# Performance work log

Measured on AMD Instinct MI355X. Metric: run time of the kernel, lower is better.

Reference implementation:

```python
import jax
import jax.numpy as jnp
from jax import lax


D_MODEL = 4096
BATCH = 2
SEQ = 8192
DEPTH = 2

HEAD_DIM = 128
MIX_WIDTH = D_MODEL
A_HEADS = MIX_WIDTH // (2 * HEAD_DIM)
B_HEADS = MIX_WIDTH // (2 * HEAD_DIM)
A_WIDTH = A_HEADS * HEAD_DIM
B_WIDTH = B_HEADS * HEAD_DIM
HGRN_CHUNK = 64
SB_Q_BLOCK = 128
NSA_HEADS = MIX_WIDTH // HEAD_DIM
NSA_KV_HEADS = 4
NSA_GROUP = NSA_HEADS // NSA_KV_HEADS
KV_WIDTH = NSA_KV_HEADS * HEAD_DIM
CMP_LEN = 32
CMP_STRIDE = 16
SLC_LEN = 64
SLC_TOP = 16
WINDOW = 512
NSA_Q_BLOCK = 64
N_MEM = 256
XA_HEADS = 4
XA_WIDTH = XA_HEADS * HEAD_DIM
D_FF = ((8 * D_MODEL // 3 + 255) // 256) * 256
CONV_W = 3
ROPE_THETA = 10000.0
DN_ALPHA = (2 * DEPTH) ** 0.25
DN_BETA = (8 * DEPTH) ** -0.25
N_EVEN = (DEPTH + 1) // 2
N_ODD = DEPTH // 2
LN_EPS = 1e-5
RMS_EPS = 1e-6
NEG_INF = -1e30
FORCE_SCORE = 1e9


def layer_norm(x, g, b):
    xf = x.astype(jnp.float32)
    mu = jnp.mean(xf, axis=-1, keepdims=True)
    var = jnp.mean(jnp.square(xf - mu), axis=-1, keepdims=True)
    y = (xf - mu) * lax.rsqrt(var + LN_EPS) * g.astype(jnp.float32) + b.astype(jnp.float32)
    return y.astype(x.dtype)


def rope(t, pos):
    half = t.shape[-1] // 2
    inv_freq = ROPE_THETA ** (-jnp.arange(half, dtype=jnp.float32) / half)
    ang = pos.astype(jnp.float32)[:, None] * inv_freq[None, :]
    cos = jnp.cos(ang)[None, :, None, :]
    sin = jnp.sin(ang)[None, :, None, :]
    tf = t.astype(jnp.float32)
    t1, t2 = tf[..., :half], tf[..., half:]
    return jnp.concatenate([t1 * cos - t2 * sin, t2 * cos + t1 * sin], axis=-1).astype(t.dtype)


def masked_softmax(s, mask):
    s = jnp.where(mask, s, NEG_INF)
    return jnp.where(mask, jax.nn.softmax(s, axis=-1), 0.0)


def hgrn2_chunked(q, f_logit, i, lb):
    B, S, H, Dk = q.shape
    Dv = i.shape[-1]
    C = HGRN_CHUNK
    NC = S // C
    zf = f_logit.astype(jnp.float32)
    log_f = jnp.log(lb + (1.0 - lb) * jax.nn.sigmoid(zf))
    k = (1.0 - lb) * jax.nn.sigmoid(-zf)

    def chunks(t):
        return t.reshape(B, NC, C, H, t.shape[-1]).transpose(1, 0, 3, 2, 4)

    qc = chunks(q.astype(jnp.float32))
    kc = chunks(k)
    vc = chunks(i.astype(jnp.float32))
    bc = jnp.cumsum(chunks(log_f), axis=3)
    causal = jnp.tril(jnp.ones((C, C), dtype=bool))[:, :, None]

    def step(state, inp):
        q_, k_, v_, b_ = inp
        diff = b_[:, :, :, None, :] - b_[:, :, None, :, :]
        decay = jnp.exp(jnp.where(causal, diff, -jnp.inf))
        scores = jnp.einsum('bhtd,bhtsd->bhts', q_, decay * k_[:, :, None, :, :])
        o = jnp.einsum('bhts,bhsv->bhtv', scores, v_)
        o = o + jnp.einsum('bhtd,bhdv->bhtv', q_ * jnp.exp(b_), state)
        b_last = b_[:, :, -1, :]
        k_dec = k_ * jnp.exp(b_last[:, :, None, :] - b_)
        state = state * jnp.exp(b_last)[..., None] + jnp.einsum('bhsd,bhsv->bhdv', k_dec, v_)
        return state, o

    state0 = jnp.zeros((B, H, Dk, Dv), jnp.float32)
    _, o = lax.scan(step, state0, (qc, kc, vc, bc))
    return o.transpose(1, 0, 3, 2, 4).reshape(B, S, H, Dv)


def stick_breaking_attention(q, k, v):
    B, S, H, Dh = q.shape
    nb = S // SB_Q_BLOCK
    scale = Dh ** -0.5
    key_pos = jnp.arange(S)
    qb = q.reshape(B, nb, SB_Q_BLOCK, H, Dh).transpose(1, 0, 3, 2, 4)

    def block(args):
        q_blk, bi = args
        z = jnp.einsum('bhqd,bshd->bhqs', q_blk, k, preferred_element_type=jnp.float32) * scale
        t = bi * SB_Q_BLOCK + jnp.arange(SB_Q_BLOCK)
        mask = key_pos[None, :] < t[:, None]
        log_1m = jnp.where(mask, jax.nn.log_sigmoid(-z), 0.0)
        rev = lax.cumsum(log_1m, axis=3, reverse=True) - log_1m
        w = jnp.where(mask, jnp.exp(jax.nn.log_sigmoid(z) + rev), 0.0)
        return jnp.einsum('bhqs,bshd->bqhd', w.astype(v.dtype), v)

    out = lax.map(block, (qb, jnp.arange(nb)))
    return out.transpose(1, 0, 2, 3, 4).reshape(B, S, H, Dh)


def hgrn_stickbreak_mixer(h, w_in, lb, norm_w, w_out):
    B, S, _ = h.shape
    proj = h @ w_in
    cuts = [A_WIDTH, 2 * A_WIDTH, 3 * A_WIDTH, 4 * A_WIDTH, 4 * A_WIDTH + B_WIDTH, 4 * A_WIDTH + 2 * B_WIDTH]
    a_q, a_f, a_i, a_g, b_q, b_k, b_v = jnp.split(proj, cuts, axis=-1)

    def heads(t, n):
        return t.reshape(B, S, n, HEAD_DIM)

    o_a = hgrn2_chunked(heads(a_q, A_HEADS), heads(a_f, A_HEADS), heads(a_i, A_HEADS),
                        lb.reshape(A_HEADS, HEAD_DIM))
    gate = jax.nn.silu(heads(a_g, A_HEADS).astype(jnp.float32))
    o_a = o_a * lax.rsqrt(jnp.mean(jnp.square(o_a), axis=-1, keepdims=True) + RMS_EPS) \
        * norm_w.astype(jnp.float32) * gate
    o_b = stick_breaking_attention(heads(b_q, B_HEADS), heads(b_k, B_HEADS), heads(b_v, B_HEADS))
    o = jnp.concatenate([o_a.astype(h.dtype).reshape(B, S, A_WIDTH), o_b.reshape(B, S, B_WIDTH)], axis=-1)
    return o @ w_out


def compress_blocks(t, pos_emb, w1, w2, n_cmp):
    idx = jnp.arange(n_cmp)[:, None] * CMP_STRIDE + jnp.arange(CMP_LEN)[None, :]
    blocks = t[:, idx] + pos_emb[None, None, :, None, :]
    hid = jax.nn.gelu(jnp.einsum('bnlgd,lde->bnge', blocks, w1), approximate=False)
    return jnp.einsum('bnge,ef->bngf', hid, w2)


def nsa_mixer(h, w_in, cmp_pos, cmp_w1, cmp_w2, w_out, pos):
    B, S, _ = h.shape
    G, R, Dh = NSA_KV_HEADS, NSA_GROUP, HEAD_DIM
    scale = Dh ** -0.5
    proj = h @ w_in
    q_w = NSA_HEADS * Dh
    cuts = [q_w + j * KV_WIDTH for j in range(7)]
    q, kc, vc, ks, vs, kw, vw, gl = jnp.split(proj, cuts, axis=-1)
    q = q.reshape(B, S, NSA_HEADS, Dh)
    q_nope = q.reshape(B, S, G, R, Dh)
    q_rot = rope(q, pos).reshape(B, S, G, R, Dh)
    kc, vc, ks, vs, kw, vw = [t.reshape(B, S, G, Dh) for t in (kc, vc, ks, vs, kw, vw)]
    ks = rope(ks, pos)
    kw = rope(kw, pos)
    gates = jax.nn.sigmoid(gl.astype(jnp.float32)).reshape(B, S, G, R, 3)

    n_cmp = (S - CMP_LEN) // CMP_STRIDE + 1
    k_cmp = compress_blocks(kc, cmp_pos[0], cmp_w1[0], cmp_w2[0], n_cmp)
    v_cmp = compress_blocks(vc, cmp_pos[1], cmp_w1[1], cmp_w2[1], n_cmp)
    cmp_start = jnp.arange(n_cmp) * CMP_STRIDE
    cmp_end = cmp_start + CMP_LEN - 1
    n_slc = S // SLC_LEN
    n_top = min(SLC_TOP, n_slc)
    slc_start = jnp.arange(n_slc) * SLC_LEN
    overlap = ((cmp_start[:, None] < slc_start[None, :] + SLC_LEN)
               & (cmp_start[:, None] + CMP_LEN > slc_start[None, :])).astype(jnp.float32)
    k_blocks = ks.reshape(B, n_slc, SLC_LEN, G, Dh).transpose(0, 3, 1, 2, 4)
    v_blocks = vs.reshape(B, n_slc, SLC_LEN, G, Dh).transpose(0, 3, 1, 2, 4)
    b_ix = jnp.arange(B)[:, None, None, None]
    g_ix = jnp.arange(G)[None, :, None, None]
    kw_pad = jnp.pad(kw, ((0, 0), (WINDOW, 0), (0, 0), (0, 0)))
    vw_pad = jnp.pad(vw, ((0, 0), (WINDOW, 0), (0, 0), (0, 0)))
    QB = NSA_Q_BLOCK
    nb = S // QB

    def block(bi):
        q0 = bi * QB
        t = q0 + jnp.arange(QB)
        qr = lax.dynamic_slice_in_dim(q_rot, q0, QB, axis=1)
        qn = lax.dynamic_slice_in_dim(q_nope, q0, QB, axis=1)
        gt = lax.dynamic_slice_in_dim(gates, q0, QB, axis=1)
        s_c = jnp.einsum('bqgrd,bngd->bgrqn', qn, k_cmp, preferred_element_type=jnp.float32) * scale
        p_c = masked_softmax(s_c, cmp_end[None, :] <= t[:, None])
        o_c = jnp.einsum('bgrqn,bngd->bqgrd', p_c.astype(v_cmp.dtype), v_cmp)
        imp = jnp.einsum('bgrqn,nj->bgqj', p_c, overlap)
        cur = t // SLC_LEN
        j = jnp.arange(n_slc)
        forced = (j[None, :] == 0) | (j[None, :] == cur[:, None]) | (j[None, :] == cur[:, None] - 1)
        allowed = j[None, :] * SLC_LEN <= t[:, None]
        score = jnp.where(forced, FORCE_SCORE, jnp.where(allowed, imp, -1.0))
        _, idx = lax.top_k(score, n_top)
        k_sel = k_blocks[b_ix, g_ix, idx]
        v_sel = v_blocks[b_ix, g_ix, idx]
        tok = idx[..., None] * SLC_LEN + jnp.arange(SLC_LEN)
        smask = (tok <= t[None, None, :, None, None]).reshape(B, G, 1, QB, n_top * SLC_LEN)
        s_s = jnp.einsum('bqgrd,bgqkld->bgrqkl', qr, k_sel, preferred_element_type=jnp.float32) * scale
        p_s = masked_softmax(s_s.reshape(B, G, R, QB, n_top * SLC_LEN), smask)
        o_s = jnp.einsum('bgrqkl,bgqkld->bqgrd',
                         p_s.reshape(B, G, R, QB, n_top, SLC_LEN).astype(v_sel.dtype), v_sel)
        kwb = lax.dynamic_slice_in_dim(kw_pad, q0, QB + WINDOW, axis=1)
        vwb = lax.dynamic_slice_in_dim(vw_pad, q0, QB + WINDOW, axis=1)
        kp = q0 - WINDOW + jnp.arange(QB + WINDOW)
        wmask = (kp[None, :] >= 0) & (kp[None, :] <= t[:, None]) & (kp[None, :] > t[:, None] - WINDOW)
        s_w = jnp.einsum('bqgrd,bkgd->bgrqk', qr, kwb, preferred_element_type=jnp.float32) * scale
        p_w = masked_softmax(s_w, wmask)
        o_w = jnp.einsum('bgrqk,bkgd->bqgrd', p_w.astype(vwb.dtype), vwb)
        out = gt[..., 0:1] * o_c + gt[..., 1:2] * o_s + gt[..., 2:3] * o_w
        return out.astype(h.dtype)

    o = lax.map(block, jnp.arange(nb))
    o = o.transpose(1, 0, 2, 3, 4, 5).reshape(B, S, NSA_HEADS * Dh)
    return o @ w_out


def memory_cross_attention(h, mem, w_q, w_kv, w_o):
    B, S, _ = h.shape
    q = (h @ w_q).reshape(B, S, XA_HEADS, HEAD_DIM)
    kv = (mem @ w_kv).reshape(mem.shape[0], mem.shape[1], 2, XA_HEADS, HEAD_DIM)
    k, v = kv[:, :, 0], kv[:, :, 1]
    s = jnp.einsum('bshd,bmhd->bhsm', q, k, preferred_element_type=jnp.float32) * HEAD_DIM ** -0.5
    p = jax.nn.softmax(s, axis=-1)
    o = jnp.einsum('bhsm,bmhd->bshd', p.astype(v.dtype), v).reshape(B, S, XA_WIDTH)
    return o @ w_o


def conv_glu_ffn(h, w_up, conv_w, w_down):
    S = h.shape[1]
    a, u = jnp.split(h @ w_up, 2, axis=-1)
    a_pad = jnp.pad(a, ((0, 0), (CONV_W - 1, 0), (0, 0)))
    c = conv_w[CONV_W - 1] * a
    for tap in range(CONV_W - 1):
        c = c + conv_w[tap] * a_pad[:, tap:tap + S]
    return (jax.nn.gelu(c, approximate=False) * u) @ w_down


# ... rest of the reference not shown
```

## Files before the change

### kernel.hip

```cpp
#include <hip/hip_runtime.h>
#include <cstdio>
#include <cstdint>
namespace pg8 {
#define PG8_LAS __attribute__((address_space(3)))
typedef unsigned short bf16_t;
typedef short bf16x8 __attribute__((ext_vector_type(8)));
typedef float f32x4 __attribute__((ext_vector_type(4)));
typedef unsigned u32x4 __attribute__((ext_vector_type(4)));
constexpr int BM = 256, BK = 64, HALF = 128, HTB = HALF * BK * 2  , STAGE_BYTES = 8 * HTB, NXCD = 8, WGM = 8;

__host__ __device__ __forceinline__ int lds_byte(int r, int c) { const int st = (r >> 4) * 2 + (c >> 5), rr = r & 15, cc = c & 31, ob = rr * 64 + cc * 2; return st * 1024 + (ob ^ (((ob >> 9) & 1) << 5)); }
__host__ __device__ __forceinline__ void stage_rc(int b, int& R, int& C) { const int st = b / 1024, sb = b % 1024, swz = sb ^ (((sb >> 9) & 1) << 5); R = (st >> 1) * 16 + swz / 64; C = (st & 1) * 32 + (swz % 64) / 2; }
__host__ __device__ __forceinline__ int perm32(int rho) { const int n = rho >> 4, i = rho & 15; return 8 * (i >> 2) + 4 * n + (i & 3); }

struct Unit { int pm, pn; };
struct Gemm { const bf16_t* A; const bf16_t* Bt; int M, N, K; };

struct StaticOrder {
    int nM, nN, nwg, G, c;
    __host__ __device__ void init(int M, int N, int G_, int c_) { nM = M / BM; nN = N / BM; nwg = nM * nN; G = G_; c = c_; }
    __host__ __device__ bool next(int i, Unit& u) const {
        const long L = (long)i * G + c; if (L >= nwg) return false;
        int wgid = (int)L; { const int q = nwg / NXCD, r = nwg % NXCD, xcd = wgid % NXCD, off = wgid / NXCD; wgid = (xcd < r ? xcd * (q + 1) : r * (q + 1) + (xcd - r) * q) + off; }
        const int nig = WGM * nN, gid = wgid / nig, fm = gid * WGM, gsz = (nM - fm) < WGM ? (nM - fm) : WGM;
// ... 686 lines not shown
    if (JOB == CJ_NSA) {
        transpose_mat_fold(F, A.in[IN_NSA_W_IN], DM, NSA_IN, (bf16*)(ws + WS_W_NSAIN), A.in[IN_LN_G] + 2 * DM, A.in[IN_LN_B] + 2 * DM, cs + FO_NSA, b2 + FO_NSA, c0, nw);
        transpose_mat(F, A.in[IN_NSA_W_OUT], DM, DM, (bf16*)(ws + WS_W_NSAOUT), c0, nw); }
    if (JOB == CJ_L1A || JOB == CJ_L1B) { const int l = 1;
        if (JOB == CJ_L1A) {
            transpose_mat_fold(F, A.in[IN_XA_WQ] + (size_t)l * DM * XW, DM, XW, (bf16*)(ws + WS_W_XQ) + (size_t)l * XW * DM, A.in[IN_LN_G] + (size_t)(3 * l) * DM, A.in[IN_LN_B] + (size_t)(3 * l) * DM, cs + FO_XQ + l * XW, b2 + FO_XQ + l * XW, c0, nw);
            transpose_mat(F, A.in[IN_XA_WKV] + (size_t)l * DM * 2 * XW, DM, 2 * XW, (bf16*)(ws + WS_W_XKV) + (size_t)l * 2 * XW * DM, c0, nw);
            transpose_mat(F, A.in[IN_XA_WO] + (size_t)l * XW * DM, XW, DM, (bf16*)(ws + WS_W_XO) + (size_t)l * DM * XW, c0, nw); }
        transpose_mat_fold(F, A.in[IN_FFN_UP] + (size_t)l * DM * DFF2, DM, DFF2, (bf16*)(ws + WS_W_UP) + (size_t)l * DFF2 * DM, A.in[IN_LN_G] + (size_t)(3 * l + 1) * DM, A.in[IN_LN_B] + (size_t)(3 * l + 1) * DM,
                           cs + FO_UP + l * DFF2, b2 + FO_UP + l * DFF2, c0, nw, JOB == CJ_L1A ? 0 : 1, 2); }
}
__device__ __forceinline__ void cvt_flat(Frame& F, const float* src, bf16* dst, long n8) {
    for (long i = (long)F.bid * NTHR + F.tid; i < n8; i += (long)F.G * NTHR) {
        const f32x4 a = *(const f32x4*)(src + i * 8), b = *(const f32x4*)(src + i * 8 + 4);
        v4u o; o.x = pk2(a.x, a.y); o.y = pk2(a.z, a.w); o.z = pk2(b.x, b.y); o.w = pk2(b.z, b.w);
        *(v4u*)(dst + i * 8) = o; }
}
__device__ __forceinline__ void p0_prologue(Frame& F, const Args& A) {
    unsigned char* ws = F.ws;
    long long* cs = (long long*)(ws + WS_FOLD); long long* b2 = cs + FO_N;
    transpose_mat(F, A.in[IN_AB_W_IN], DM, AB_IN, (bf16*)(ws + WS_W_ABIN));
    transpose_mat(F, A.in[IN_AB_W_OUT], DM, DM, (bf16*)(ws + WS_W_ABOUT));
    { const int l = 0;
        transpose_mat_fold(F, A.in[IN_XA_WQ] + (size_t)l * DM * XW, DM, XW, (bf16*)(ws + WS_W_XQ) + (size_t)l * XW * DM, A.in[IN_LN_G] + (size_t)(3 * l) * DM, A.in[IN_LN_B] + (size_t)(3 * l) * DM, cs + FO_XQ + l * XW, b2 + FO_XQ + l * XW);
        transpose_mat(F, A.in[IN_XA_WKV] + (size_t)l * DM * 2 * XW, DM, 2 * XW, (bf16*)(ws + WS_W_XKV) + (size_t)l * 2 * XW * DM);
        transpose_mat(F, A.in[IN_XA_WO] + (size_t)l * XW * DM, XW, DM, (bf16*)(ws + WS_W_XO) + (size_t)l * DM * XW);
        transpose_mat_fold(F, A.in[IN_FFN_UP] + (size_t)l * DM * DFF2, DM, DFF2, (bf16*)(ws + WS_W_UP) + (size_t)l * DFF2 * DM, A.in[IN_LN_G] + (size_t)(3 * l + 1) * DM, A.in[IN_LN_B] + (size_t)(3 * l + 1) * DM, cs + FO_UP + l * DFF2, b2 + FO_UP + l * DFF2); }
    for (int l = 0; l < 2; ++l) {
        transpose_mat(F, A.in[IN_NSA_CMP_W1] + (size_t)l * 32 * HD * HD, 32 * HD, HD, (bf16*)(ws + WS_W_C1) + (size_t)l * HD * 32 * HD);
        transpose_mat(F, A.in[IN_NSA_CMP_W2] + (size_t)l * HD * HD, HD, HD, (bf16*)(ws + WS_W_C2) + (size_t)l * HD * HD);
    }
    cvt_flat(F, A.in[IN_X], (bf16*)(ws + WS_HB), (long)MTOK * DM / 8);
    cvt_flat(F, A.in[IN_MEM], (bf16*)(ws + WS_MEMB), (long)BATCH * NMEM * DM / 8);
    { v4u z = {0u, 0u, 0u, 0u}; v4u* p = (v4u*)((bf16*)(ws + WS_W_NSAIN) + (size_t)NSA_IN * DM); const long n = (long)(NSA_INP - NSA_IN) * DM / 8;
      for (long i = (long)F.bid * NTHR + F.tid; i < n; i += (long)F.G * NTHR) p[i] = z; }
    { float* tab = (float*)(ws + WS_ROPE);
      for (int i = F.bid * NTHR + F.tid; i < SEQ * 64; i += F.G * NTHR) { const int t = i >> 6, d = i & 63;
          float sn, cs; sincosf((float)t * powf(10000.0f, -(float)d * (1.0f / 64.0f)), &sn, &cs); tab[(size_t)t * 128 + d] = cs; tab[(size_t)t * 128 + 64 + d] = sn; } }
    { const float* lbp = A.in[IN_HGRN_LB]; float* lbo = (float*)(ws + WS_LB);
      for (int i = F.bid * NTHR + F.tid; i < A_W; i += F.G * NTHR) { const float a = lbp[i], b = lbp[A_W + i], m = fmaxf(a, b), ea = __expf(a - m), eb = __expf(b - m); lbo[i] = ea / (ea + eb); } }
}

__device__ __forceinline__ void ln_phase(Frame& F, const bf16* Y, const float* g, const float* b, float* h32) {
    const int gw = F.bid * NWAVES + F.wave, NGW = F.G * NWAVES;
    for (int m = gw; m < MTOK; m += NGW) {
        const v4u* yr = (const v4u*)(Y + (size_t)m * DM) + F.lane;
        float v[8][8]; float s = 0.f;
#pragma unroll
        for (int j = 0; j < 8; ++j) { const v4u x = yr[64 * j];
            v[j][0] = bflo(x.x); v[j][1] = bfhi(x.x); v[j][2] = bflo(x.y); v[j][3] = bfhi(x.y); v[j][4] = bflo(x.z); v[j][5] = bfhi(x.z); v[j][6] = bflo(x.w); v[j][7] = bfhi(x.w);
#pragma unroll
            for (int q = 0; q < 8; ++q) s += v[j][q]; }
        const float mean = wave_sum(s) * (1.f / DM); float s2 = 0.f;
#pragma unroll
        for (int j = 0; j < 8; ++j)
#pragma unroll
            for (int q = 0; q < 8; ++q) { v[j][q] -= mean; s2 += v[j][q] * v[j][q]; }
        const float rstd = 1.f / sqrtf(wave_sum(s2) * (1.f / DM) + LN_EPS);
#pragma unroll
        for (int j = 0; j < 8; ++j) { const int c0 = 8 * F.lane + 512 * j;
            const f32x4 g0 = *(const f32x4*)(g + c0), g1 = *(const f32x4*)(g + c0 + 4), b0 = *(const f32x4*)(b + c0), b1 = *(const f32x4*)(b + c0 + 4);
            f32x4 r0, r1;
            r0.x = v[j][0] * rstd * g0.x + b0.x; r0.y = v[j][1] * rstd * g0.y + b0.y; r0.z = v[j][2] * rstd * g0.z + b0.z; r0.w = v[j][3] * rstd * g0.w + b0.w;
            r1.x = v[j][4] * rstd * g1.x + b1.x; r1.y = v[j][5] * rstd * g1.y + b1.y; r1.z = v[j][6] * rstd * g1.z + b1.z; r1.w = v[j][7] * rstd * g1.w + b1.w;
            *(f32x4*)(h32 + (size_t)m * DM + c0) = r0; *(f32x4*)(h32 + (size_t)m * DM + c0 + 4) = r1; }
    }
}

__device__ __forceinline__ void convglu_phase(Frame& F, const bf16* UP, const float* cw, bf16* Gm) {
    constexpr int NCG = DFF / 8, RB = 16, NRB = MTOK / RB;
    const long nitems = (long)NCG * NRB;
    for (long it = (long)F.bid * NTHR + F.tid; it < nitems; it += (long)F.G * NTHR) {
        const int cg = (int)(it % NCG), rb = (int)(it / NCG), c0 = cg * 8, t0 = rb * RB;
        float w0[8], w1[8], w2[8];
#pragma unroll
        for (int j = 0; j < 8; ++j) { w0[j] = cw[c0 + j]; w1[j] = cw[DFF + c0 + j]; w2[j] = cw[2 * DFF + c0 + j]; }
        float am2[8], am1[8];
        if ((t0 & (SEQ - 1)) == 0) {
#pragma unroll
            for (int j = 0; j < 8; ++j) { am2[j] = 0.f; am1[j] = 0.f; }
        } else {
            const v4u x2 = *(const v4u*)(UP + (size_t)(t0 - 2) * DFF2 + c0), x1 = *(const v4u*)(UP + (size_t)(t0 - 1) * DFF2 + c0);
            am2[0] = bflo(x2.x); am2[1] = bfhi(x2.x); am2[2] = bflo(x2.y); am2[3] = bfhi(x2.y); am2[4] = bflo(x2.z); am2[5] = bfhi(x2.z); am2[6] = bflo(x2.w); am2[7] = bfhi(x2.w);
            am1[0] = bflo(x1.x); am1[1] = bfhi(x1.x); am1[2] = bflo(x1.y); am1[3] = bfhi(x1.y); am1[4] = bflo(x1.z); am1[5] = bfhi(x1.z); am1[6] = bflo(x1.w); am1[7] = bfhi(x1.w);
        }
#pragma unroll 4
        for (int r = 0; r < RB; ++r) {
            const size_t row = (size_t)(t0 + r);
            const v4u xa = *(const v4u*)(UP + row * DFF2 + c0), xu = *(const v4u*)(UP + row * DFF2 + DFF + c0);
            float a[8], u[8];
            a[0] = bflo(xa.x); a[1] = bfhi(xa.x); a[2] = bflo(xa.y); a[3] = bfhi(xa.y); a[4] = bflo(xa.z); a[5] = bfhi(xa.z); a[6] = bflo(xa.w); a[7] = bfhi(xa.w);
            u[0] = bflo(xu.x); u[1] = bfhi(xu.x); u[2] = bflo(xu.y); u[3] = bfhi(xu.y); u[4] = bflo(xu.z); u[5] = bfhi(xu.z); u[6] = bflo(xu.w); u[7] = bfhi(xu.w);
            float o[8];
#pragma unroll
            for (int j = 0; j < 8; j += 2) {
                const float c0v = w2[j] * a[j] + w1[j] * am1[j] + w0[j] * am2[j], c1v = w2[j + 1] * a[j + 1] + w1[j + 1] * am1[j + 1] + w0[j + 1] * am2[j + 1];
                const pg8::f32x2 gg = pg8::gelu_pk((pg8::f32x2){c0v, c1v}); o[j] = gg.x * u[j]; o[j + 1] = gg.y * u[j + 1]; }
            v4u w; w.x = pk2(o[0], o[1]); w.y = pk2(o[2], o[3]); w.z = pk2(o[4], o[5]); w.w = pk2(o[6], o[7]);
            *(v4u*)(Gm + row * DFF + c0) = w;
#pragma unroll
            for (int j = 0; j < 8; ++j) { am2[j] = am1[j]; am1[j] = a[j]; }
        }
    }
}

__device__ __forceinline__ void xattn_phase(Frame& F, const bf16* XQ, const bf16* XKV, bf16* XO) {
    const int tid = F.tid, wid = F.wave, lane = F.lane, r32 = lane & 31, hi = lane >> 5;
    LAS char* lds = (LAS char*)F.lds;
    LAS float* wsc = (LAS float*)(lds + ATT_WS_OFF + wid * 256);
    const int vb0 = (int)(uintptr_t)(lds + ATT_V_OFF) + v_rd_base(lane);
    KVDma dm; kv_dma_init(dm, 2 * XW, 2 * XW, wid, lane);
    constexpr int NU = (MTOK / 256) * XH;
    for (int u = F.bid; u < NU; u += F.G) {
        const int head = u % XH, rbk = u / XH, row0 = rbk * 256, b = row0 / SEQ;
        const bf16* Kh = XKV + (size_t)b * NMEM * 2 * XW + head * HD; const bf16* Vh = Kh + XW;
        bf16x8 qr[8]; load_q(qr, XQ + (size_t)(row0 + wid * 32 + r32) * XW + head * HD + hi * 8);
        float m_reg = -1e30f, l_reg = 0.f; f32x16 o[4] = {};
        __syncthreads();
        kv_dma(dm, Kh, Vh, lds, 0, wid);
        for (int j = 0; j < NMEM / KVBLK; ++j) {
            const int buf = (j & 1) * ATT_BUF;
            VM_WAIT(); __syncthreads();
            if (j + 1 < NMEM / KVBLK) kv_dma(dm, Kh + (size_t)(j + 1) * KVBLK * 2 * XW, Vh + (size_t)(j + 1) * KVBLK * 2 * XW, lds, ATT_BUF - buf, wid);
            f32x16 p0, p1; qkt(p0, p1, lds + buf + ATT_K_OFF, qr, r32, hi);
            float alpha; softmax_tile(p0, p1, m_reg, l_reg, alpha);
            rescale_o(o, alpha, wsc, r32, hi);
            bf16x8 pa0, pa1, pa2, pa3; pack_p(p0, p1, pa0, pa1, pa2, pa3);
            pv_d0(o, vb0 + buf, pa0, pa1, pa2, pa3);
        }
        if (hi == 0) wsc[32 + r32] = l_reg; LDS_WAIT();
        bf16* Ow = XO + (size_t)(row0 + wid * 32) * XW + head * HD;
#pragma unroll
        for (int r = 0; r < 16; ++r) { const int orow = crow(r, hi); const float rl = __builtin_amdgcn_rcpf(wsc[32 + orow]);
#pragma unroll
            for (int d0 = 0; d0 < 4; ++d0) Ow[(size_t)orow * XW + d0 * 32 + r32] = (bf16)f2bf(o[d0][r] * rl); }
        LDS_WAIT();
    }
}

template <int K>
__device__ __forceinline__ f32x4 mma_tile(const LAS char* A, int lda, const LAS char* B, int ldb, int fr, int fq) {
    f32x4 acc = {0.f, 0.f, 0.f, 0.f};
#pragma unroll
    for (int k0 = 0; k0 < K; k0 += 32) {
        const bf16x8 a = *(const LAS bf16x8*)(A + fr * lda + (k0 + 8 * fq) * 2);
        const bf16x8 b = *(const LAS bf16x8*)(B + fr * ldb + (k0 + 8 * fq) * 2);
        acc = __builtin_amdgcn_mfma_f32_16x16x32_bf16(a, b, acc, 0, 0, 0);
    }
    return acc;
}
constexpr int HG_CH = 64, HG_NC = SEQ / HG_CH, HG_ITEMS = BATCH * A_HEADS * HG_NC;
constexpr int HG_QT = 0, HG_KT = 17408, HG_KH = 34816, HG_VT = 53248, HG_PT = 71680, HG_SEG = 80896;
constexpr int HG_SP = 17408, HG_OT = 52224;
__device__ __forceinline__ void hgrn_phase_a(Frame& F, const bf16* P0, const float* lbv, bf16* QTg, bf16* OINTRA, bf16* DS, float* DEC) {
    LAS char* lds = (LAS char*)F.lds;
    const int tid = F.tid, wid = F.wave, lane = F.lane, fr = lane & 15, fq = lane >> 4;
    const int d = tid & 127, sq = tid >> 7;
    for (int it = F.bid; it < HG_ITEMS; it += F.G) {
        const int c = it % HG_NC, bh = it / HG_NC, h = bh % A_HEADS, b = bh / A_HEADS;
        const size_t row0 = (size_t)b * SEQ + (size_t)c * HG_CH;
        const float lb = lbv[h * HD + d], omlb = 1.f - lb;
        float cum[16], kk[16];
        { float run = 0.f;
#pragma unroll
          for (int j = 0; j < 16; ++j) { const float z = bf2f(P0[(row0 + 16 * sq + j) * AB_IN + A_W + h * HD + d]); const float sg = sigmoidf_(z);
              run += __logf(lb + omlb * sg); cum[j] = run; kk[j] = omlb * (1.f - sg); }
          ((LAS float*)(lds + HG_SEG))[sq * 128 + d] = run; }
        LDS_WAIT(); __syncthreads();
        float base = 0.f, total = 0.f;
#pragma unroll
        for (int q = 0; q < 4; ++q) { const float sgm = ((LAS float*)(lds + HG_SEG))[q * 128 + d]; total += sgm; if (q < sq) base += sgm; }
        unsigned kh[8], vt[8];
#pragma unroll
        for (int j = 0; j < 16; j += 2) {
            float e[2][3]; unsigned short vr[2];
#pragma unroll
            for (int jj = 0; jj < 2; ++jj) { const int s = 16 * sq + j + jj; const float bb = base + cum[j + jj];
                const float q = bf2f(P0[(row0 + s) * AB_IN + h * HD + d]); vr[jj] = P0[(row0 + s) * AB_IN + 2 * A_W + h * HD + d];
                const float qt = q * __expf(bb), kt = kk[j + jj] * __expf(-bb), kht = kk[j + jj] * __expf(total - bb);
                const unsigned short qb16 = (unsigned short)f2bf(qt);
                *(LAS unsigned short*)(lds + HG_QT + s * 272 + d * 2) = qb16; QTg[(row0 + s) * A_W + h * HD + d] = qb16;
                *(LAS unsigned short*)(lds + HG_KT + s * 272 + d * 2) = (unsigned short)f2bf(kt);
                e[jj][0] = kht; }
            kh[j >> 1] = pk2(e[0][0], e[1][0]); vt[j >> 1] = (unsigned)vr[0] | ((unsigned)vr[1] << 16);
        }
        { LAS v4u* pk = (LAS v4u*)(lds + HG_KH + d * 144 + sq * 32); pk[0] = (v4u){kh[0], kh[1], kh[2], kh[3]}; pk[1] = (v4u){kh[4], kh[5], kh[6], kh[7]};
          LAS v4u* pv = (LAS v4u*)(lds + HG_VT + d * 144 + sq * 32); pv[0] = (v4u){vt[0], vt[1], vt[2], vt[3]}; pv[1] = (v4u){vt[4], vt[5], vt[6], vt[7]}; }
        if (sq == 3) DEC[(size_t)it * HD + d] = __expf(total);
        LDS_WAIT(); __syncthreads();
#pragma unroll
        for (int k = 0; k < 2; ++k) { const int tau = 2 * wid + k, ti = tau >> 2, si = tau & 3;
            f32x4 acc = {0.f, 0.f, 0.f, 0.f};
            if (si <= ti) acc = mma_tile<128>(lds + HG_QT + ti * 16 * 272, 272, lds + HG_KT + si * 16 * 272, 272, fr, fq);
#pragma unroll
            for (int i = 0; i < 4; ++i) { const int t = 16 * ti + 4 * fq + i, s = 16 * si + fr; const float v = (s <= t) ? acc[i] : 0.f;
                *(LAS unsigned short*)(lds + HG_PT + t * 144 + s * 2) = (unsigned short)f2bf(v); } }
        LDS_WAIT(); __syncthreads();
#pragma unroll
        for (int k = 0; k < 4; ++k) { const int tau = wid + 8 * k, ti = tau >> 3, vi = tau & 7;
            const f32x4 acc = mma_tile<64>(lds + HG_VT + vi * 16 * 144, 144, lds + HG_PT + ti * 16 * 144, 144, fr, fq);
            v2u w; w.x = pk2(acc[0], acc[1]); w.y = pk2(acc[2], acc[3]);
            *(v2u*)(OINTRA + (row0 + 16 * ti + fr) * A_W + h * HD + 16 * vi + 4 * fq) = w; }
#pragma unroll
        for (int k = 0; k < 8; ++k) { const int tau = wid + 8 * k, vi = tau >> 3, ki = tau & 7;
            const f32x4 acc = mma_tile<64>(lds + HG_KH + ki * 16 * 144, 144, lds + HG_VT + vi * 16 * 144, 144, fr, fq);
            v2u w; w.x = pk2(acc[0], acc[1]); w.y = pk2(acc[2], acc[3]);
            *(v2u*)(DS + ((size_t)it * HD + 16 * vi + fr) * HD + 16 * ki + 4 * fq) = w; }
        LDS_WAIT(); __syncthreads();
    }
}
__device__ __forceinline__ void hgrn_phase_b(Frame& F, const bf16* DS, const float* DEC, bf16* SPREV) {
    const int tid = F.tid, dvl = tid >> 5, dk4 = (tid & 31) * 4;
    for (int item = F.bid; item < BATCH * A_HEADS * 8; item += F.G) {
        const int sl = item & 7, bh = item >> 3, dv = sl * 16 + dvl;
        f32x4 S = {0.f, 0.f, 0.f, 0.f};
        for (int c0 = 0; c0 < HG_NC; c0 += 8) {
            f32x4 ds[8], dc[8];
#pragma unroll
            for (int k = 0; k < 8; ++k) { const size_t it = (size_t)bh * HG_NC + c0 + k; const v2u x = *(const v2u*)(DS + (it * HD + dv) * HD + dk4);
                ds[k] = (f32x4){bflo(x.x), bfhi(x.x), bflo(x.y), bfhi(x.y)}; dc[k] = *(const f32x4*)(DEC + it * HD + dk4); }
#pragma unroll
            for (int k = 0; k < 8; ++k) { const size_t it = (size_t)bh * HG_NC + c0 + k;
                v2u w; w.x = pk2(S.x, S.y); w.y = pk2(S.z, S.w); *(v2u*)(SPREV + (it * HD + dv) * HD + dk4) = w;
                S = S * dc[k] + ds[k]; }
        }
    }
}
__device__ __forceinline__ void hgrn_phase_c(Frame& F, const bf16* P0, const bf16* QTg, const bf16* OINTRA, const bf16* SPREV, const float* nw, bf16* Ob) {
    LAS char* lds = (LAS char*)F.lds;
    const int tid = F.tid, wid = F.wave, lane = F.lane, fr = lane & 15, fq = lane >> 4;
    for (int it = F.bid; it < HG_ITEMS; it += F.G) {
        const int c = it % HG_NC, bh = it / HG_NC, h = bh % A_HEADS, b = bh / A_HEADS;
        const size_t row0 = (size_t)b * SEQ + (size_t)c * HG_CH;
        { const int s = tid >> 3, ch = (tid & 7) * 16; const bf16* src = QTg + (row0 + s) * A_W + h * HD + ch;
          const v4u x0 = *(const v4u*)src, x1 = *(const v4u*)(src + 8); LAS v4u* dst = (LAS v4u*)(lds + HG_QT + s * 272 + ch * 2); dst[0] = x0; dst[1] = x1; }
        { const int dv = tid >> 2, ch = (tid & 3) * 32; const bf16* src = SPREV + ((size_t)it * HD + dv) * HD + ch;
          const v4u x0 = *(const v4u*)src, x1 = *(const v4u*)(src + 8), x2 = *(const v4u*)(src + 16), x3 = *(const v4u*)(src + 24);
          LAS v4u* dst = (LAS v4u*)(lds + HG_SP + dv * 272 + ch * 2); dst[0] = x0; dst[1] = x1; dst[2] = x2; dst[3] = x3; }
        LDS_WAIT(); __syncthreads();
#pragma unroll
        for (int k = 0; k < 4; ++k) { const int tau = wid + 8 * k, ti = tau >> 3, vi = tau & 7;
            const f32x4 acc = mma_tile<128>(lds + HG_SP + vi * 16 * 272, 272, lds + HG_QT + ti * 16 * 272, 272, fr, fq);
            const int t = 16 * ti + fr, dv = 16 * vi + 4 * fq; const v2u oi = *(const v2u*)(OINTRA + (row0 + t) * A_W + h * HD + dv);
            *(LAS f32x4*)(lds + HG_OT + (t * 132 + dv) * 4) = (f32x4){acc[0] + bflo(oi.x), acc[1] + bfhi(oi.x), acc[2] + bflo(oi.y), acc[3] + bfhi(oi.y)}; }
        LDS_WAIT(); __syncthreads();
#pragma unroll
        for (int k = 0; k < 8; ++k) { const int t = wid * 8 + k;
            const float v0 = *(LAS float*)(lds + HG_OT + (t * 132 + lane) * 4), v1 = *(LAS float*)(lds + HG_OT + (t * 132 + 64 + lane) * 4);
            const float ss = wave_sum(v0 * v0 + v1 * v1); const float r = 1.f / sqrtf(ss * (1.f / HD) + RMS_EPS);
            const float g0 = bf2f(P0[(row0 + t) * AB_IN + 3 * A_W + h * HD + lane]), g1 = bf2f(P0[(row0 + t) * AB_IN + 3 * A_W + h * HD + 64 + lane]);
            Ob[(row0 + t) * DM + h * HD + lane] = (bf16)f2bf(v0 * r * nw[lane] * g0 * sigmoidf_(g0));
            Ob[(row0 + t) * DM + h * HD + 64 + lane] = (bf16)f2bf(v1 * r * nw[64 + lane] * g1 * sigmoidf_(g1)); }
        LDS_WAIT(); __syncthreads();
    }
}

constexpr float SB_CUT = -160.f;
__device__ __forceinline__ void sb_phase(Frame& F, const bf16* P0, bf16* Ob) {
    const int tid = F.tid, wid = F.wave, lane = F.lane, r32 = lane & 31, hi = lane >> 5;
    LAS char* lds = (LAS char*)F.lds;
    const int vb0 = (int)(uintptr_t)(lds + ATT_V_OFF) + v_rd_base(lane);
    KVDma dm; kv_dma_init(dm, AB_IN, AB_IN, wid, lane);
    constexpr int NQB = SEQ / 256, NU = BATCH * B_HEADS * NQB;
    for (int rd = 0; ; ++rd) {
        const int idx = (rd & 1) ? rd * F.G + (F.G - 1 - F.bid) : rd * F.G + F.bid;
        if (rd * F.G >= NU) break;
        if (idx >= NU) continue;
        const int qb = NQB - 1 - idx / (BATCH * B_HEADS), bh = idx % (BATCH * B_HEADS), head = bh % B_HEADS, b = bh / B_HEADS;
        const size_t rowb = (size_t)b * SEQ; const int q0 = qb * 256;
        const bf16* Kh = P0 + rowb * AB_IN + 4 * A_W + B_W + head * HD; const bf16* Vh = Kh + B_W;
        const int tw0 = q0 + wid * 32, t = tw0 + r32;
        bf16x8 qr[8]; load_q(qr, P0 + (rowb + t) * AB_IN + 4 * A_W + head * HD + hi * 8);
        float R = 0.f; f32x16 o[4] = {};
        const int jtop = (q0 + 254) >> 6;
        LAS unsigned* dflag = (LAS unsigned*)(lds + ATT_X_OFF);
        if (lane == 0) { dflag[wid] = 0u; dflag[8 + wid] = 0u; }
        LDS_WAIT(); __syncthreads();
        kv_dma(dm, Kh + (size_t)jtop * KVBLK * AB_IN, Vh + (size_t)jtop * KVBLK * AB_IN, lds, 0, wid);
        int buf = 0;
        for (int j = jtop; j >= 0; --j, buf = ATT_BUF - buf) {
            VM_WAIT(); __syncthreads();
            { unsigned alld = 1u;
#pragma unroll
              for (int w = 0; w < NWAVES; ++w) alld &= dflag[((j + 1) & 1) * 8 + w];
              if (__builtin_amdgcn_readfirstlane(alld)) break; }
            if (j > 0) kv_dma(dm, Kh + (size_t)(j - 1) * KVBLK * AB_IN, Vh + (size_t)(j - 1) * KVBLK * AB_IN, lds, ATT_BUF - buf, wid);
            const int k0 = j * KVBLK;
            if (k0 < tw0 + 31) {
                f32x16 p0, p1; qkt(p0, p1, lds + buf + ATT_K_OFF, qr, r32, hi);
                const bool need_mask = (k0 + 63 >= tw0);
                float L0[16], L1[16];
#pragma unroll
                for (int r = 0; r < 16; ++r) {
                    const float z0 = p0[r] * ATT_C, z1 = p1[r] * ATT_C;
                    float l0 = -(fmaxf(z0, 0.f) + __builtin_amdgcn_logf(1.f + __builtin_amdgcn_exp2f(-fabsf(z0))));
                    float l1 = -(fmaxf(z1, 0.f) + __builtin_amdgcn_logf(1.f + __builtin_amdgcn_exp2f(-fabsf(z1))));
                    if (need_mask) { if (k0 + crow(r, hi) >= t) l0 = 0.f; if (k0 + 32 + crow(r, hi) >= t) l1 = 0.f; }
                    L0[r] = l0; L1[r] = l1; p0[r] = z0 + l0; p1[r] = z1 + l1;
                }
                SBAR();
                float Sg[16];
#pragma unroll
                for (int gi = 0; gi < 4; ++gi) {
                    const float a = (L0[4 * gi] + L0[4 * gi + 1]) + (L0[4 * gi + 2] + L0[4 * gi + 3]), c = (L1[4 * gi] + L1[4 * gi + 1]) + (L1[4 * gi + 2] + L1[4 * gi + 3]);
                    auto ra = __builtin_amdgcn_permlane32_swap(__float_as_uint(a), __float_as_uint(a), false, false);
                    auto rc = __builtin_amdgcn_permlane32_swap(__float_as_uint(c), __float_as_uint(c), false, false);
                    Sg[2 * gi] = __uint_as_float(ra[0]); Sg[2 * gi + 1] = __uint_as_float(ra[1]); Sg[8 + 2 * gi] = __uint_as_float(rc[0]); Sg[8 + 2 * gi + 1] = __uint_as_float(rc[1]);
                }
                float run = R;
#pragma unroll
                for (int s = 15; s >= 0; --s) { const float tt = run; run += Sg[s]; Sg[s] = tt; }
                const float Rn = run;
                SBAR();
#pragma unroll
                for (int gi = 0; gi < 4; ++gi) {
                    float base0 = hi ? Sg[2 * gi + 1] : Sg[2 * gi], base1 = hi ? Sg[8 + 2 * gi + 1] : Sg[8 + 2 * gi];
                    float r3 = base0, r2 = r3 + L0[4 * gi + 3], r1 = r2 + L0[4 * gi + 2], r0 = r1 + L0[4 * gi + 1];
                    p0[4 * gi + 3] = __builtin_amdgcn_exp2f(p0[4 * gi + 3] + r3); p0[4 * gi + 2] = __builtin_amdgcn_exp2f(p0[4 * gi + 2] + r2);
                    p0[4 * gi + 1] = __builtin_amdgcn_exp2f(p0[4 * gi + 1] + r1); p0[4 * gi + 0] = __builtin_amdgcn_exp2f(p0[4 * gi + 0] + r0);
                    r3 = base1; r2 = r3 + L1[4 * gi + 3]; r1 = r2 + L1[4 * gi + 2]; r0 = r1 + L1[4 * gi + 1];
                    p1[4 * gi + 3] = __builtin_amdgcn_exp2f(p1[4 * gi + 3] + r3); p1[4 * gi + 2] = __builtin_amdgcn_exp2f(p1[4 * gi + 2] + r2);
                    p1[4 * gi + 1] = __builtin_amdgcn_exp2f(p1[4 * gi + 1] + r1); p1[4 * gi + 0] = __builtin_amdgcn_exp2f(p1[4 * gi + 0] + r0);
                }
                R = Rn;
                { const unsigned dn = __all(R < SB_CUT) ? 1u : 0u; if (lane == 0) dflag[(j & 1) * 8 + wid] = dn; }
                if (need_mask) {
#pragma unroll
                    for (int r = 0; r < 16; ++r) { if (k0 + crow(r, hi) >= t) p0[r] = 0.f; if (k0 + 32 + crow(r, hi) >= t) p1[r] = 0.f; }
                }
                bf16x8 pa0, pa1, pa2, pa3; pack_p(p0, p1, pa0, pa1, pa2, pa3);
                pv_d0(o, vb0 + buf, pa0, pa1, pa2, pa3);
            }
        }
        bf16* Ow = Ob + (rowb + tw0) * DM + A_W + head * HD;
#pragma unroll
        for (int r = 0; r < 16; ++r) { const int orow = crow(r, hi);
#pragma unroll
            for (int d0 = 0; d0 < 4; ++d0) Ow[(size_t)orow * DM + d0 * 32 + r32] = (bf16)f2bf(o[d0][r]); }
    }
}

constexpr int P1_KC = 4096, P1_VC = 4608, P1_KS = 5120, P1_VS = 5632, P1_KW = 6144, P1_VW = 6656, P1_GL = 7168;
__device__ __forceinline__ void nsa_rope_phase(Frame& F, const bf16* P1, const float* TAB, bf16* QROT, bf16* KSROT, bf16* KWROT, bf16* OVL) {
    const int gw = F.bid * NWAVES + F.wave, NGW = F.G * NWAVES, lane = F.lane, hsub = lane >> 3, d0 = (lane & 7) * 8;
    for (int m = gw; m < MTOK; m += NGW) {
        const int t = m & (SEQ - 1);
        const f32x4 c0 = *(const f32x4*)(TAB + (size_t)t * 128 + d0), c1 = *(const f32x4*)(TAB + (size_t)t * 128 + d0 + 4);
        const f32x4 s0 = *(const f32x4*)(TAB + (size_t)t * 128 + 64 + d0), s1 = *(const f32x4*)(TAB + (size_t)t * 128 + 64 + d0 + 4);
        const float cs[8] = {c0.x, c0.y, c0.z, c0.w, c1.x, c1.y, c1.z, c1.w}, sn[8] = {s0.x, s0.y, s0.z, s0.w, s1.x, s1.y, s1.z, s1.w};
        const bf16* row = P1 + (size_t)m * NSA_INP;
#pragma unroll
        for (int hb = 0; hb < 5; ++hb) {
            const int hh = hb * 8 + hsub;
            const bf16* src; bf16* dst;
            if (hh < 32) { src = row + hh * HD; dst = QROT + (size_t)m * DM + hh * HD; }
            else if (hh < 36) { src = row + P1_KS + (hh - 32) * HD; dst = KSROT + (size_t)m * KVW + (hh - 32) * HD; }
            else { src = row + P1_KW + (hh - 36) * HD; dst = KWROT + (size_t)m * KVW + (hh - 36) * HD; }
            const v4u a = *(const v4u*)(src + d0), bq = *(const v4u*)(src + 64 + d0);
            const unsigned aw[4] = {a.x, a.y, a.z, a.w}, bw[4] = {bq.x, bq.y, bq.z, bq.w}; unsigned o1[4], o2[4];
#pragma unroll
            for (int q = 0; q < 4; ++q) { const float x1l = bflo(aw[q]), x1h = bfhi(aw[q]), x2l = bflo(bw[q]), x2h = bfhi(bw[q]);
                o1[q] = pk2(x1l * cs[2 * q] - x2l * sn[2 * q], x1h * cs[2 * q + 1] - x2h * sn[2 * q + 1]);
                o2[q] = pk2(x2l * cs[2 * q] + x1l * sn[2 * q], x2h * cs[2 * q + 1] + x1h * sn[2 * q + 1]); }
            *(v4u*)(dst + d0) = (v4u){o1[0], o1[1], o1[2], o1[3]}; *(v4u*)(dst + 64 + d0) = (v4u){o2[0], o2[1], o2[2], o2[3]};
        }
    }
    for (int i = F.bid * NTHR + F.tid; i < NCMPP * NSLC; i += F.G * NTHR) { const int n = i / NSLC, j = i % NSLC;
        OVL[i] = (n < NCMP && n >= 4 * j - 1 && n <= 4 * j + 3) ? (bf16)0x3f80u : (bf16)0u; }
}
constexpr int CM_A = 0, CM_B = 17408, CM_H = 17408 + 34816;
__device__ __forceinline__ void nsa_compress_phase(Frame& F, const bf16* P1, const float* pos, const bf16* W1t, const bf16* W2t, bf16* KCMP, bf16* VCMP) {
    LAS char* lds = (LAS char*)F.lds;
    const int tid = F.tid, wid = F.wave, lane = F.lane, fr = lane & 15, fq = lane >> 4;
    for (int item = F.bid; item < 128; item += F.G) {
        const int nt = item & 7, g = (item >> 3) & 3, b = (item >> 5) & 1, which = item >> 6;
        const bf16* w1 = W1t + (size_t)which * HD * 32 * HD; const bf16* w2 = W2t + (size_t)which * HD * HD;
        const float* posw = pos + (size_t)which * 32 * HD;
        f32x4 acc[4];
#pragma unroll
        for (int k = 0; k < 4; ++k) acc[k] = (f32x4){0.f, 0.f, 0.f, 0.f};
        for (int l = 0; l < 32; ++l) {
            { const int r = tid >> 3, ch = (tid & 7) * 16, n = nt * 64 + r; unsigned w[8];
              if (n < NCMP) { const bf16* src = P1 + ((size_t)b * SEQ + 16 * n + l) * NSA_INP + P1_KC + which * KVW + g * HD + ch;
                  const v4u x0 = *(const v4u*)src, x1 = *(const v4u*)(src + 8); const unsigned xs[8] = {x0.x, x0.y, x0.z, x0.w, x1.x, x1.y, x1.z, x1.w};
#pragma unroll
                  for (int q = 0; q < 8; ++q) w[q] = pk2(bflo(xs[q]) + posw[l * HD + ch + 2 * q], bfhi(xs[q]) + posw[l * HD + ch + 2 * q + 1]);
              } else {
#pragma unroll
                  for (int q = 0; q < 8; ++q) w[q] = 0u; }
              LAS v4u* dst = (LAS v4u*)(lds + CM_A + r * 272 + ch * 2); dst[0] = (v4u){w[0], w[1], w[2], w[3]}; dst[1] = (v4u){w[4], w[5], w[6], w[7]}; }
            { const int e = tid >> 2, ch = (tid & 3) * 32; const bf16* src = w1 + (size_t)e * 32 * HD + l * HD + ch;
              const v4u x0 = *(const v4u*)src, x1 = *(const v4u*)(src + 8), x2 = *(const v4u*)(src + 16), x3 = *(const v4u*)(src + 24);
              LAS v4u* dst = (LAS v4u*)(lds + CM_B + e * 272 + ch * 2); dst[0] = x0; dst[1] = x1; dst[2] = x2; dst[3] = x3; }
            LDS_WAIT(); __syncthreads();
#pragma unroll
            for (int k = 0; k < 4; ++k) { const int tau = wid + 8 * k, ni = tau >> 3, ei = tau & 7;
                acc[k] += mma_tile<128>(lds + CM_A + ni * 16 * 272, 272, lds + CM_B + ei * 16 * 272, 272, fr, fq); }
            LDS_WAIT(); __syncthreads();
        }
#pragma unroll
        for (int k = 0; k < 4; ++k) { const int tau = wid + 8 * k, ni = tau >> 3, ei = tau & 7;
#pragma unroll
            for (int i = 0; i < 4; ++i) *(LAS unsigned short*)(lds + CM_H + (16 * ni + 4 * fq + i) * 272 + (16 * ei + fr) * 2) = (unsigned short)f2bf(gelu1(acc[k][i])); }
        { const int f = tid >> 2, ch = (tid & 3) * 32; const bf16* src = w2 + (size_t)f * HD + ch;
          const v4u x0 = *(const v4u*)src, x1 = *(const v4u*)(src + 8), x2 = *(const v4u*)(src + 16), x3 = *(const v4u*)(src + 24);
// ... 296 lines not shown
```

Baseline: 13.87 ms.

## Vectorize HGRN chunk prologue and RMS-norm epilogue global accesses

Phase A of the HGRN chunk kernel now has each thread handle 8 contiguous channels over 2 rows. Each thread issues 16-byte global loads of q, gate and v, where it previously read one scalar bf16 per thread per row. The per-channel cumulative log-decay scan is rebuilt with wave shuffles plus a cross-wave LDS reduction. The transposed KH/V tiles are staged through extra LDS buffers. The phase C RMS-norm/gating epilogue is also reworked to use 16-wide vector LDS reads, shuffle reductions and 16-byte global gate loads and output stores. Together these aim to cut narrow uncoalesced global traffic, at the cost of more LDS space, an extra barrier and more register pressure.

```diff
diff --git a/kernel.hip b/kernel.hip
--- a/kernel.hip
+++ b/kernel.hip
@@ -862,41 +862,61 @@
 constexpr int HG_CH = 64, HG_NC = SEQ / HG_CH, HG_ITEMS = BATCH * A_HEADS * HG_NC;
 constexpr int HG_QT = 0, HG_KT = 17408, HG_KH = 34816, HG_VT = 53248, HG_PT = 71680, HG_SEG = 80896;
 constexpr int HG_SP = 17408, HG_OT = 52224;
+constexpr int HG_WT = 80896, HG_KHS = 86016, HG_VS = 103424;
 __device__ __forceinline__ void hgrn_phase_a(Frame& F, const bf16* P0, const float* lbv, bf16* QTg, bf16* OINTRA, bf16* DS, float* DEC) {
     LAS char* lds = (LAS char*)F.lds;
     const int tid = F.tid, wid = F.wave, lane = F.lane, fr = lane & 15, fq = lane >> 4;
-    const int d = tid & 127, sq = tid >> 7;
+    const int dg = tid & 15, sq = tid >> 4;
+    const int d = tid & 127, sq16 = tid >> 7;
     for (int it = F.bid; it < HG_ITEMS; it += F.G) {
         const int c = it % HG_NC, bh = it / HG_NC, h = bh % A_HEADS, b = bh / A_HEADS;
         const size_t row0 = (size_t)b * SEQ + (size_t)c * HG_CH;
-        const float lb = lbv[h * HD + d], omlb = 1.f - lb;
-        float cum[16], kk[16];
-        { float run = 0.f;
-#pragma unroll
-          for (int j = 0; j < 16; ++j) { const float z = bf2f(P0[(row0 + 16 * sq + j) * AB_IN + A_W + h * HD + d]); const float sg = sigmoidf_(z);
-              run += __logf(lb + omlb * sg); cum[j] = run; kk[j] = omlb * (1.f - sg); }
-          ((LAS float*)(lds + HG_SEG))[sq * 128 + d] = run; }
+        float lb[8], q[2][8], kk[2][8], cum[2][8]; v4u vraw[2];
+        { const f32x4 l0 = *(const f32x4*)(lbv + h * HD + 8 * dg), l1 = *(const f32x4*)(lbv + h * HD + 8 * dg + 4);
+          lb[0] = l0.x; lb[1] = l0.y; lb[2] = l0.z; lb[3] = l0.w; lb[4] = l1.x; lb[5] = l1.y; lb[6] = l1.z; lb[7] = l1.w; }
+#pragma unroll
+        for (int rr = 0; rr < 2; ++rr) { const bf16* rowp = P0 + (row0 + 2 * sq + rr) * AB_IN + h * HD + 8 * dg;
+            const v4u zq = *(const v4u*)(rowp + A_W), qq = *(const v4u*)rowp; vraw[rr] = *(const v4u*)(rowp + 2 * A_W);
+            const unsigned zw[4] = {zq.x, zq.y, zq.z, zq.w}, qw[4] = {qq.x, qq.y, qq.z, qq.w};
+#pragma unroll
+            for (int j = 0; j < 8; ++j) { const float z = (j & 1) ? bfhi(zw[j >> 1]) : bflo(zw[j >> 1]); q[rr][j] = (j & 1) ? bfhi(qw[j >> 1]) : bflo(qw[j >> 1]);
+                const float sg = sigmoidf_(z), omlb = 1.f - lb[j]; kk[rr][j] = omlb * (1.f - sg);
+                const float lf = __logf(lb[j] + omlb * sg); cum[rr][j] = rr ? cum[0][j] + lf : lf; } }
+        float pre[8];
+#pragma unroll
+        for (int j = 0; j < 8; ++j) { const float seg = cum[1][j]; float x = seg; const float t1 = __shfl_up(x, 16); if (lane >= 16) x += t1; const float t2 = __shfl_up(x, 32); if (lane >= 32) x += t2;
+            pre[j] = x - seg; if (lane >= 48) ((LAS float*)(lds + HG_WT))[wid * 128 + 8 * dg + j] = x; }
         LDS_WAIT(); __syncthreads();
-        float base = 0.f, total = 0.f;
-#pragma unroll
-        for (int q = 0; q < 4; ++q) { const float sgm = ((LAS float*)(lds + HG_SEG))[q * 128 + d]; total += sgm; if (q < sq) base += sgm; }
-        unsigned kh[8], vt[8];
-#pragma unroll
-        for (int j = 0; j < 16; j += 2) {
-            float e[2][3]; unsigned short vr[2];
-#pragma unroll
-            for (int jj = 0; jj < 2; ++jj) { const int s = 16 * sq + j + jj; const float bb = base + cum[j + jj];
-                const float q = bf2f(P0[(row0 + s) * AB_IN + h * HD + d]); vr[jj] = P0[(row0 + s) * AB_IN + 2 * A_W + h * HD + d];
-                const float qt = q * __expf(bb), kt = kk[j + jj] * __expf(-bb), kht = kk[j + jj] * __expf(total - bb);
-                const unsigned short qb16 = (unsigned short)f2bf(qt);
-                *(LAS unsigned short*)(lds + HG_QT + s * 272 + d * 2) = qb16; QTg[(row0 + s) * A_W + h * HD + d] = qb16;
-                *(LAS unsigned short*)(lds + HG_KT + s * 272 + d * 2) = (unsigned short)f2bf(kt);
-                e[jj][0] = kht; }
-            kh[j >> 1] = pk2(e[0][0], e[1][0]); vt[j >> 1] = (unsigned)vr[0] | ((unsigned)vr[1] << 16);
-        }
-        { LAS v4u* pk = (LAS v4u*)(lds + HG_KH + d * 144 + sq * 32); pk[0] = (v4u){kh[0], kh[1], kh[2], kh[3]}; pk[1] = (v4u){kh[4], kh[5], kh[6], kh[7]};
-          LAS v4u* pv = (LAS v4u*)(lds + HG_VT + d * 144 + sq * 32); pv[0] = (v4u){vt[0], vt[1], vt[2], vt[3]}; pv[1] = (v4u){vt[4], vt[5], vt[6], vt[7]}; }
-        if (sq == 3) DEC[(size_t)it * HD + d] = __expf(total);
+        float total[8];
+#pragma unroll
+        for (int j = 0; j < 8; ++j) total[j] = 0.f;
+#pragma unroll
+        for (int w = 0; w < NWAVES; ++w) { const f32x4 a0 = *(const LAS f32x4*)(lds + HG_WT + (w * 128 + 8 * dg) * 4), a1 = *(const LAS f32x4*)(lds + HG_WT + (w * 128 + 8 * dg + 4) * 4);
+            const float av[8] = {a0.x, a0.y, a0.z, a0.w, a1.x, a1.y, a1.z, a1.w};
+#pragma unroll
+            for (int j = 0; j < 8; ++j) { total[j] += av[j]; if (w < wid) pre[j] += av[j]; } }
+#pragma unroll
+        for (int rr = 0; rr < 2; ++rr) { const int s = 2 * sq + rr; unsigned qt[4], kt[4], kh[4];
+#pragma unroll
+            for (int j = 0; j < 8; j += 2) { const float b0 = pre[j] + cum[rr][j], b1 = pre[j + 1] + cum[rr][j + 1];
+                qt[j >> 1] = pk2(q[rr][j] * __expf(b0), q[rr][j + 1] * __expf(b1));
+                kt[j >> 1] = pk2(kk[rr][j] * __expf(-b0), kk[rr][j + 1] * __expf(-b1));
+                kh[j >> 1] = pk2(kk[rr][j] * __expf(total[j] - b0), kk[rr][j + 1] * __expf(total[j + 1] - b1)); }
+            const v4u qv = {qt[0], qt[1], qt[2], qt[3]};
+            *(LAS v4u*)(lds + HG_QT + s * 272 + dg * 16) = qv; *(v4u*)(QTg + (row0 + s) * A_W + h * HD + 8 * dg) = qv;
+            *(LAS v4u*)(lds + HG_KT + s * 272 + dg * 16) = (v4u){kt[0], kt[1], kt[2], kt[3]};
+            *(LAS v4u*)(lds + HG_KHS + s * 272 + dg * 16) = (v4u){kh[0], kh[1], kh[2], kh[3]};
+            *(LAS v4u*)(lds + HG_VS + s * 272 + dg * 16) = vraw[rr]; }
+        if (sq == 31) { f32x4 e0, e1; e0.x = __expf(total[0]); e0.y = __expf(total[1]); e0.z = __expf(total[2]); e0.w = __expf(total[3]); e1.x = __expf(total[4]); e1.y = __expf(total[5]); e1.z = __expf(total[6]); e1.w = __expf(total[7]);
+            *(f32x4*)(DEC + (size_t)it * HD + 8 * dg) = e0; *(f32x4*)(DEC + (size_t)it * HD + 8 * dg + 4) = e1; }
+        LDS_WAIT(); __syncthreads();
+        { unsigned kh[8], vt[8];
+#pragma unroll
+          for (int j = 0; j < 16; j += 2) { const int s = 16 * sq16 + j;
+              kh[j >> 1] = (unsigned)*(const LAS unsigned short*)(lds + HG_KHS + s * 272 + d * 2) | ((unsigned)*(const LAS unsigned short*)(lds + HG_KHS + (s + 1) * 272 + d * 2) << 16);
+              vt[j >> 1] = (unsigned)*(const LAS unsigned short*)(lds + HG_VS + s * 272 + d * 2) | ((unsigned)*(const LAS unsigned short*)(lds + HG_VS + (s + 1) * 272 + d * 2) << 16); }
+          LAS v4u* pk = (LAS v4u*)(lds + HG_KH + d * 144 + sq16 * 32); pk[0] = (v4u){kh[0], kh[1], kh[2], kh[3]}; pk[1] = (v4u){kh[4], kh[5], kh[6], kh[7]};
+          LAS v4u* pv = (LAS v4u*)(lds + HG_VT + d * 144 + sq16 * 32); pv[0] = (v4u){vt[0], vt[1], vt[2], vt[3]}; pv[1] = (v4u){vt[4], vt[5], vt[6], vt[7]}; }
         LDS_WAIT(); __syncthreads();
 #pragma unroll
         for (int k = 0; k < 2; ++k) { const int tau = 2 * wid + k, ti = tau >> 2, si = tau & 3;
@@ -954,13 +974,19 @@
             const int t = 16 * ti + fr, dv = 16 * vi + 4 * fq; const v2u oi = *(const v2u*)(OINTRA + (row0 + t) * A_W + h * HD + dv);
             *(LAS f32x4*)(lds + HG_OT + (t * 132 + dv) * 4) = (f32x4){acc[0] + bflo(oi.x), acc[1] + bfhi(oi.x), acc[2] + bflo(oi.y), acc[3] + bfhi(oi.y)}; }
         LDS_WAIT(); __syncthreads();
-#pragma unroll
-        for (int k = 0; k < 8; ++k) { const int t = wid * 8 + k;
-            const float v0 = *(LAS float*)(lds + HG_OT + (t * 132 + lane) * 4), v1 = *(LAS float*)(lds + HG_OT + (t * 132 + 64 + lane) * 4);
-            const float ss = wave_sum(v0 * v0 + v1 * v1); const float r = 1.f / sqrtf(ss * (1.f / HD) + RMS_EPS);
-            const float g0 = bf2f(P0[(row0 + t) * AB_IN + 3 * A_W + h * HD + lane]), g1 = bf2f(P0[(row0 + t) * AB_IN + 3 * A_W + h * HD + 64 + lane]);
-            Ob[(row0 + t) * DM + h * HD + lane] = (bf16)f2bf(v0 * r * nw[lane] * g0 * sigmoidf_(g0));
-            Ob[(row0 + t) * DM + h * HD + 64 + lane] = (bf16)f2bf(v1 * r * nw[64 + lane] * g1 * sigmoidf_(g1)); }
+        { const int t = tid >> 3, dv0 = (tid & 7) * 16;
+          float v[16]; float ss = 0.f;
+#pragma unroll
+          for (int q4 = 0; q4 < 4; ++q4) { const f32x4 x = *(const LAS f32x4*)(lds + HG_OT + (t * 132 + dv0 + 4 * q4) * 4); v[4 * q4] = x.x; v[4 * q4 + 1] = x.y; v[4 * q4 + 2] = x.z; v[4 * q4 + 3] = x.w;
+              ss += (x.x * x.x + x.y * x.y) + (x.z * x.z + x.w * x.w); }
+          ss += __shfl_xor(ss, 1); ss += __shfl_xor(ss, 2); ss += __shfl_xor(ss, 4);
+          const float r = 1.f / sqrtf(ss * (1.f / HD) + RMS_EPS);
+          const bf16* gp = P0 + (row0 + t) * AB_IN + 3 * A_W + h * HD + dv0; const v4u g0 = *(const v4u*)gp, g1 = *(const v4u*)(gp + 8);
+          const unsigned gw[8] = {g0.x, g0.y, g0.z, g0.w, g1.x, g1.y, g1.z, g1.w}; unsigned o[8];
+#pragma unroll
+          for (int j = 0; j < 8; ++j) { const float ga = bflo(gw[j]), gb = bfhi(gw[j]);
+              o[j] = pk2(v[2 * j] * r * nw[dv0 + 2 * j] * ga * sigmoidf_(ga), v[2 * j + 1] * r * nw[dv0 + 2 * j + 1] * gb * sigmoidf_(gb)); }
+          bf16* op = Ob + (row0 + t) * DM + h * HD + dv0; *(v4u*)op = (v4u){o[0], o[1], o[2], o[3]}; *(v4u*)(op + 8) = (v4u){o[4], o[5], o[6], o[7]}; }
         LDS_WAIT(); __syncthreads();
     }
 }
```

Measured after the change: 13.76 ms. Within noise of the previous version (-0.8%).
